# Performance work log

Measured on AMD Instinct MI355X. Metric: run time of the kernel, lower is better.

The kernel has to match this reference:

```python
import functools
import jax, jax.numpy as jnp
from jax import lax

D_MODEL = 1024
BATCH = 2
SEQ = 16384
DEPTH = 4
DEC_BATCH = 16
DEC_SEQ = 32
PAST_LEN = 2048

CHUNK = 64
Q_BLOCK = 128
MIX_WIDTH = D_MODEL
SB_WIDTH = MIX_WIDTH // 2
RET_WIDTH = MIX_WIDTH - SB_WIDTH
SB_HEAD_DIM = 64
SB_HEADS = SB_WIDTH // SB_HEAD_DIM
RET_HEAD_DIM = 128
RET_HEADS = RET_WIDTH // RET_HEAD_DIM
IN_SPLITS = (SB_WIDTH, 2 * SB_WIDTH, 3 * SB_WIDTH, 3 * SB_WIDTH + RET_WIDTH,
             3 * SB_WIDTH + 2 * RET_WIDTH, 3 * SB_WIDTH + 3 * RET_WIDTH)
IN_WIDTH = 3 * SB_WIDTH + 4 * RET_WIDTH
D_FF = ((8 * D_MODEL + 3 * 256 - 1) // (3 * 256)) * 256
N_MOD = 6
ROPE_BASE = 10000.0
EPS = 1e-6


def rms_norm(x, g):
    xf = x.astype(jnp.float32)
    y = xf * lax.rsqrt(jnp.mean(xf * xf, axis=-1, keepdims=True) + EPS)
    return (y * g.astype(jnp.float32)).astype(x.dtype)


def rotary(x, pos):
    half = x.shape[-1] // 2
    inv = ROPE_BASE ** (-jnp.arange(half, dtype=jnp.float32) / half)
    ang = pos.astype(jnp.float32)[:, None] * inv[None, :]
    cos, sin = jnp.cos(ang)[:, None, :], jnp.sin(ang)[:, None, :]
    xf = x.astype(jnp.float32)
    x1, x2 = xf[..., :half], xf[..., half:]
    return jnp.concatenate([x1 * cos - x2 * sin, x1 * sin + x2 * cos], axis=-1).astype(x.dtype)


def retention_log_decay():
    return jnp.log1p(-jnp.exp2(-5.0 - jnp.arange(RET_HEADS, dtype=jnp.float32)))


def modulation(c, w_ada, b_ada):
    mod = jax.nn.silu(c) @ w_ada + b_ada
    return tuple(m[:, None, :] for m in jnp.split(mod, N_MOD, axis=-1))


def project_heads(h, w_in, pos):
    B, T, _ = h.shape
    q_sb, k_sb, v_sb, q_r, k_r, v_r, gate = jnp.split(h @ w_in, IN_SPLITS, axis=-1)
    q_sb = q_sb.reshape(B, T, SB_HEADS, SB_HEAD_DIM)
    k_sb = k_sb.reshape(B, T, SB_HEADS, SB_HEAD_DIM)
    v_sb = v_sb.reshape(B, T, SB_HEADS, SB_HEAD_DIM)
    q_r = rotary(q_r.reshape(B, T, RET_HEADS, RET_HEAD_DIM), pos)
    k_r = rotary(k_r.reshape(B, T, RET_HEADS, RET_HEAD_DIM), pos) * (RET_HEAD_DIM ** -0.5)
    v_r = v_r.reshape(B, T, RET_HEADS, RET_HEAD_DIM)
    return q_sb, k_sb, v_sb, q_r, k_r, v_r, gate


def stick_breaking_weights(z, mask, cum):
    log_1m = jnp.where(mask, jax.nn.log_sigmoid(-z), 0.0)
    between = lax.cumsum(log_1m, axis=3, reverse=True) - log_1m + cum[..., None]
    w = jnp.where(mask, jnp.exp(jax.nn.log_sigmoid(z) + between), 0.0)
    return w, jnp.sum(log_1m, axis=3)


def stick_breaking_prompt(q, k, v):
    B, S, H, d = q.shape
    scale = d ** -0.5
    local = jnp.arange(Q_BLOCK)
    diag_mask = local[None, :] < local[:, None]

    def query_block(i):
        qi = lax.dynamic_slice_in_dim(q, i * Q_BLOCK, Q_BLOCK, axis=1)

        def cond(carry):
            return carry[0] >= 0

        def body(carry):
            j, acc, cum = carry
            kj = lax.dynamic_slice_in_dim(k, j * Q_BLOCK, Q_BLOCK, axis=1)
            vj = lax.dynamic_slice_in_dim(v, j * Q_BLOCK, Q_BLOCK, axis=1)
            z = jnp.einsum('bqhd,bkhd->bhqk', qi, kj, preferred_element_type=jnp.float32) * scale
            mask = jnp.logical_or(j < i, diag_mask)
            w, block_sum = stick_breaking_weights(z, mask, cum)
            acc = acc + jnp.einsum('bhqk,bkhd->bqhd', w, vj.astype(jnp.float32))
            return j - 1, acc, cum + block_sum

        init = (i, jnp.zeros((B, Q_BLOCK, H, d), jnp.float32),
                jnp.zeros((B, H, Q_BLOCK), jnp.float32))
        _, acc, _ = lax.while_loop(cond, body, init)
        return acc.astype(q.dtype)

    blocks = lax.map(query_block, jnp.arange(S // Q_BLOCK, dtype=jnp.int32))
    return blocks.transpose(1, 0, 2, 3, 4).reshape(B, S, H, d)


def stick_breaking_dense(q, k, v, q_pos, k_pos):
    z = jnp.einsum('bqhd,bkhd->bhqk', q, k, preferred_element_type=jnp.float32) * (q.shape[-1] ** -0.5)
    mask = k_pos[None, :] < q_pos[:, None]
    w, _ = stick_breaking_weights(z, mask, jnp.zeros(z.shape[:3], jnp.float32))
    return jnp.einsum('bhqk,bkhd->bqhd', w, v.astype(jnp.float32)).astype(q.dtype)


def retention_chunk(q, k, v, state, log_gamma):
    L = q.shape[1]
    q, k, v = (a.astype(jnp.float32) for a in (q, k, v))
    idx = jnp.arange(L, dtype=jnp.float32)
    diff = idx[:, None] - idx[None, :]
    decay = jnp.where(diff >= 0, jnp.exp(jnp.maximum(diff, 0.0)[None] * log_gamma[:, None, None]), 0.0)
    scores = jnp.einsum('blhd,bmhd->bhlm', q, k) * decay[None]
    inner = jnp.einsum('bhlm,bmhe->blhe', scores, v)
    q_decay = jnp.exp((idx + 1.0)[:, None] * log_gamma[None, :])
    cross = jnp.einsum('blhd,bhde->blhe', q, state) * q_decay[None, :, :, None]
    k_decay = jnp.exp((L - 1.0 - idx)[:, None] * log_gamma[None, :])
    new_state = (jnp.exp(L * log_gamma)[None, :, None, None] * state
                 + jnp.einsum('blhd,blhe->bhde', k * k_decay[None, :, :, None], v))
    return inner + cross, new_state


def retention_prompt(q, k, v):
    B, S, H, dk = q.shape
    dv = v.shape[-1]
    n_chunks = S // CHUNK
    log_gamma = retention_log_decay()

    def chunks(a):
        return a.reshape(B, n_chunks, CHUNK, H, a.shape[-1]).swapaxes(0, 1)

    def body(state, xs):
        o, state = retention_chunk(xs[0], xs[1], xs[2], state, log_gamma)
        return state, o

    state, o = lax.scan(body, jnp.zeros((B, H, dk, dv), jnp.float32), (chunks(q), chunks(k), chunks(v)))
    return o.swapaxes(0, 1).reshape(B, S, H, dv), state


def core_prompt(q_sb, k_sb, v_sb, q_r, k_r, v_r):
    o_sb = stick_breaking_prompt(q_sb, k_sb, v_sb)
    o_r, st = retention_prompt(q_r, k_r, v_r)
    return o_sb, o_r.astype(q_sb.dtype), (k_sb, v_sb, st.astype(q_sb.dtype))


def core_sample(cache_k, cache_v, state, q_sb, k_sb, v_sb, q_r, k_r, v_r):
    T = q_sb.shape[1]
    past = cache_k.shape[1]
    k_all = jnp.concatenate([cache_k.astype(k_sb.dtype), k_sb], axis=1)
    v_all = jnp.concatenate([cache_v.astype(v_sb.dtype), v_sb], axis=1)
    q_pos = past + jnp.arange(T)
    k_pos = jnp.arange(past + T)
    o_sb = stick_breaking_dense(q_sb, k_all, v_all, q_pos, k_pos)
    o_r, st = retention_chunk(q_r, k_r, v_r, state.astype(jnp.float32), retention_log_decay())
    return o_sb, o_r.astype(q_sb.dtype), (k_sb, v_sb, st.astype(q_sb.dtype))


def merge_heads(o_sb, o_ret, gate, g_sb, g_ret, w_out):
    B, T = o_sb.shape[:2]
    o_sb = rms_norm(o_sb.reshape(B, T, SB_WIDTH), g_sb)
    o_ret = rms_norm(o_ret, g_ret).reshape(B, T, RET_WIDTH) * jax.nn.silu(gate)
    return jnp.concatenate([o_sb, o_ret], axis=-1) @ w_out


def swiglu(h, w_ff_in, w_ff_out):
    g, u = jnp.split(h @ w_ff_in, 2, axis=-1)
    return (jax.nn.silu(g) * u) @ w_ff_out


def trunk_layer(x, c, pos, core, g_mix, g_ffn, w_ada, b_ada, w_in, g_sb, g_ret, w_out, w_ff_in, w_ff_out):
    sh1, sc1, gt1, sh2, sc2, gt2 = modulation(c, w_ada, b_ada)
    h = rms_norm(x, g_mix) * (1 + sc1) + sh1
    q_sb, k_sb, v_sb, q_r, k_r, v_r, gate = project_heads(h, w_in, pos)
    o_sb, o_ret, new_state = core(q_sb, k_sb, v_sb, q_r, k_r, v_r)
    x = x + gt1 * merge_heads(o_sb, o_ret, gate, g_sb, g_ret, w_out)
    h = rms_norm(x, g_ffn) * (1 + sc2) + sh2
    x = x + gt2 * swiglu(h, w_ff_in, w_ff_out)
    return x, new_state


def setup_inputs(seed: int = 0) -> dict:
    key = jax.random.key(seed)
    ks = jax.random.split(key, 18)

    def nrm(k, shape, s=1.0):
        return s * jax.random.normal(k, shape, jnp.float32)

    return {
        'x_prompt': nrm(ks[0], (BATCH, SEQ, D_MODEL)),
        'x_sample': nrm(ks[1], (DEC_BATCH, DEC_SEQ, D_MODEL)),
        'cache_sb_k': nrm(ks[2], (DEPTH, DEC_BATCH, PAST_LEN, SB_HEADS, SB_HEAD_DIM)),
        'cache_sb_v': nrm(ks[3], (DEPTH, DEC_BATCH, PAST_LEN, SB_HEADS, SB_HEAD_DIM)),
        'state_ret': nrm(ks[4], (DEPTH, DEC_BATCH, RET_HEADS, RET_HEAD_DIM, RET_HEAD_DIM), 0.5),
        'c_prompt': nrm(ks[5], (BATCH, D_MODEL)),
        'c_sample': nrm(ks[6], (DEC_BATCH, D_MODEL)),
        'g_norm_mix': 1.0 + nrm(ks[7], (DEPTH, D_MODEL), 0.02),
        'g_norm_ffn': 1.0 + nrm(ks[8], (DEPTH, D_MODEL), 0.02),
        'w_ada': nrm(ks[9], (DEPTH, D_MODEL, N_MOD * D_MODEL), 0.5 * D_MODEL ** -0.5),
        'b_ada': nrm(ks[10], (DEPTH, N_MOD * D_MODEL), 0.02),
        'w_in': nrm(ks[11], (DEPTH, D_MODEL, IN_WIDTH), D_MODEL ** -0.5),
        'g_sb_out': 1.0 + nrm(ks[12], (DEPTH, SB_WIDTH), 0.02),
        'g_ret_out': 1.0 + nrm(ks[13], (DEPTH, RET_HEADS, RET_HEAD_DIM), 0.02),
        'w_out': nrm(ks[14], (DEPTH, MIX_WIDTH, D_MODEL), MIX_WIDTH ** -0.5),
        'w_ff_in': nrm(ks[15], (DEPTH, D_MODEL, 2 * D_FF), D_MODEL ** -0.5),
        'w_ff_out': nrm(ks[16], (DEPTH, D_FF, D_MODEL), D_FF ** -0.5),
        'g_final': 1.0 + nrm(ks[17], (D_MODEL,), 0.02),
    }


def reference(x_prompt, x_sample, cache_sb_k, cache_sb_v, state_ret, c_prompt, c_sample,
              g_norm_mix, g_norm_ffn, w_ada, b_ada, w_in, g_sb_out, g_ret_out, w_out,
              w_ff_in, w_ff_out, g_final):
    pos_p = jnp.arange(x_prompt.shape[1])
    pos_s = cache_sb_k.shape[2] + jnp.arange(x_sample.shape[1])
    xp, xs = x_prompt, x_sample
    kp, vp, rp, ksm, vsm, rsm = [], [], [], [], [], []
    for l in range(DEPTH):
        weights = (g_norm_mix[l], g_norm_ffn[l], w_ada[l], b_ada[l], w_in[l], g_sb_out[l],
                   g_ret_out[l], w_out[l], w_ff_in[l], w_ff_out[l])
        xp, (k_new, v_new, r_new) = trunk_layer(xp, c_prompt, pos_p, core_prompt, *weights)
        kp.append(k_new)
        vp.append(v_new)
        rp.append(r_new)
        core_s = functools.partial(core_sample, cache_sb_k[l], cache_sb_v[l], state_ret[l])
        xs, (k_new, v_new, r_new) = trunk_layer(xs, c_sample, pos_s, core_s, *weights)
        ksm.append(k_new)
        vsm.append(v_new)
        rsm.append(r_new)
    y_prompt = rms_norm(xp, g_final)
    y_sample = rms_norm(xs, g_final)
    return (y_prompt, y_sample, jnp.stack(kp), jnp.stack(vp), jnp.stack(rp),
            jnp.stack(ksm), jnp.stack(vsm), jnp.stack(rsm))
```

## Files before the change

kernel.hip:

```cpp
#include <hip/hip_runtime.h>
#include <hip/hip_cooperative_groups.h>
#include <cstdio>
#include <cstdint>
namespace cg = cooperative_groups;
namespace pg8 {
#define PG8_LAS __attribute__((address_space(3)))
typedef unsigned short bf16_t;
typedef short bf16x8 __attribute__((ext_vector_type(8)));
typedef float f32x4 __attribute__((ext_vector_type(4)));
typedef unsigned u32x4 __attribute__((ext_vector_type(4)));
constexpr int BM = 256, BK = 64, HALF = 128, HTB = HALF * BK * 2  , STAGE_BYTES = 8 * HTB, NXCD = 8, WGM = 8;

__host__ __device__ __forceinline__ int lds_byte(int r, int c) { const int st = (r >> 4) * 2 + (c >> 5), rr = r & 15, cc = c & 31, ob = rr * 64 + cc * 2; return st * 1024 + (ob ^ (((ob >> 9) & 1) << 5)); }
__host__ __device__ __forceinline__ void stage_rc(int b, int& R, int& C) { const int st = b / 1024, sb = b % 1024, swz = sb ^ (((sb >> 9) & 1) << 5); R = (st >> 1) * 16 + swz / 64; C = (st & 1) * 32 + (swz % 64) / 2; }
__host__ __device__ __forceinline__ int perm32(int rho) { const int n = rho >> 4, i = rho & 15; return 8 * (i >> 2) + 4 * n + (i & 3); }

struct Unit { int pm, pn; };
struct Gemm { const bf16_t* A; const bf16_t* Bt; int M, N, K; };

struct StaticOrder {
    int nM, nN, nwg, G, c;
    __host__ __device__ void init(int M, int N, int G_, int c_) { nM = M / BM; nN = N / BM; nwg = nM * nN; G = G_; c = c_; }
    __host__ __device__ bool next(int i, Unit& u) const {
        const long L = (long)i * G + c; if (L >= nwg) return false;
// ... 142 lines not shown
                for (int m = 0; m < 4; ++m)
#pragma unroll
                    for (int n = 0; n < 2; ++n) acc[a][b][m][n] = (f32x4){0.f, 0.f, 0.f, 0.f};
        cur = nxt; cA = nA; cB = nB; ++ui;
        if constexpr (ALIGN_EPI) { if (wr == 1) PG8_BAR; }
    }
    PG8_WAIT_V(0);
    if constexpr (!ALIGN_EPI) { if (wr == 0) PG8_BAR; }
    PG8_BAR;
    if constexpr (Epi::AFTER_DRAIN) { E.fused(acc, cur, wr, wc, fr, fq, lds, wid, lane); S.done(cur); }
#undef PG8_SA
#undef PG8_SB
#undef PG8_STAGE
#undef PG8_LDA
#undef PG8_LDB
#undef PG8_MMA
#undef PG8_WAIT_V
#undef PG8_WAIT_L
#undef PG8_BAR
#undef PG8_SCHED
}
}

#define LAS __attribute__((address_space(3)))
typedef unsigned short bf16_t;
typedef short bf16x8 __attribute__((ext_vector_type(8)));
typedef float f32x4 __attribute__((ext_vector_type(4)));
typedef float f32x2 __attribute__((ext_vector_type(2)));
typedef float f32x16 __attribute__((ext_vector_type(16)));
typedef unsigned u32x4 __attribute__((ext_vector_type(4)));
typedef unsigned u32x2 __attribute__((ext_vector_type(2)));
#define MFMA32(a, b, c) __builtin_amdgcn_mfma_f32_32x32x16_bf16((a), (b), (c), 0, 0, 0)

constexpr int DM = 1024, SEQ = 16384, NBP = 2, DEPTH = 4, DB = 16, DS = 32, PAST = 2048;
constexpr int MP = NBP * SEQ, MS = DB * DS, MT = MP + MS;
constexpr int INW = 3584, DFF = 2816, NMOD = 6144, NBI = 18;
constexpr float EPS = 1e-6f;
constexpr size_t OFF_YP = 0, OFF_YS = 33554432, OFF_KP = 34078720, OFF_VP = 101187584, OFF_RP = 168296448,
                 OFF_KS = 168820736, OFF_VS = 169869312, OFF_RS = 170917888;
constexpr size_t MiB = 1u << 20;
constexpr size_t WS_MOD = 0, MOD_BYTES = 2 * MiB; constexpr size_t WS_BAR = 1802240;
constexpr size_t WS_ROPE = 2 * MiB;
constexpr size_t WS_WIN = 10 * MiB, WS_WOUT = 38 * MiB, WS_WFI = 46 * MiB, WS_WFO = 90 * MiB;
constexpr size_t WS_X = 112 * MiB;
constexpr size_t WS_H = 242 * MiB;
constexpr size_t WS_O = 307 * MiB;
constexpr size_t WS_QKV = 372 * MiB;
constexpr size_t WS_U = 600 * MiB;
constexpr size_t WS_END = 616 * MiB;
constexpr int LDS_BYTES = 147456;

struct Params { const float* in[18]; float* out; unsigned char* ws; };

__device__ __forceinline__ unsigned f2bf(float f) { unsigned u = __builtin_bit_cast(unsigned, f); return (u + 0x7fffu + ((u >> 16) & 1u)) >> 16; }
__device__ __forceinline__ unsigned pk2(float lo, float hi) { return f2bf(lo) | (f2bf(hi) << 16); }
__device__ __forceinline__ float bf2f(unsigned h) { return __builtin_bit_cast(float, h << 16); }
__device__ __forceinline__ bf16x8 pack8(f32x4 a, f32x4 b) { u32x4 p; p.x = pk2(a.x, a.y); p.y = pk2(a.z, a.w); p.z = pk2(b.x, b.y); p.w = pk2(b.z, b.w); return __builtin_bit_cast(bf16x8, p); }
__device__ __forceinline__ float wave_sum(float v) {
#pragma unroll
    for (int o = 1; o < 64; o <<= 1) v += __shfl_xor(v, o);
    return v;
}
__device__ __forceinline__ float silu_f(float x) { return x * __builtin_amdgcn_rcpf(1.f + __expf(-x)); }
__device__ __forceinline__ int batch_of(int row) { return row < MP ? (row >> 14) : 2 + ((row - MP) >> 5); }

struct EpiQKV {
    static constexpr bool PERM = true, AFTER_DRAIN = false;
    bf16_t* QKV; float* out; int layer;
    __device__ __forceinline__ void operator()(const pg8::f32x4 (&acc)[2][2][4][2], const pg8::Unit& u, int wr, int wc, int fr, int fq) const {
        const int row0 = u.pm * 256 + wr * 64 + fr, col0 = u.pn * 256 + wc * 32 + 8 * fq;
        const bool kv = (u.pn >= 2 && u.pn < 6);
        const size_t vsel = (u.pn >= 4) ? 1 : 0;
        const size_t obase = (u.pm < 128) ? OFF_KP + vsel * (OFF_VP - OFF_KP) + (size_t)layer * MP * 512 + (size_t)row0 * 512
                                          : OFF_KS + vsel * (OFF_VS - OFF_KS) + (size_t)layer * MS * 512 + (size_t)(row0 - MP) * 512;
#pragma unroll
        for (int ai = 0; ai < 2; ++ai)
#pragma unroll
            for (int m = 0; m < 4; ++m) {
                const int row = row0 + ai * 128 + m * 16;
#pragma unroll
                for (int bj = 0; bj < 2; ++bj) {
                    const int col = col0 + bj * 128;
                    const pg8::f32x4 v0 = acc[ai][bj][m][0], v1 = acc[ai][bj][m][1];
                    u32x4 w; w.x = pg8::cvt_pk_bf16(v0[0], v0[1]); w.y = pg8::cvt_pk_bf16(v0[2], v0[3]); w.z = pg8::cvt_pk_bf16(v1[0], v1[1]); w.w = pg8::cvt_pk_bf16(v1[2], v1[3]);
                    *(u32x4*)(QKV + (size_t)row * INW + col) = w;
                    if (kv) {
                        const int c = col & 511;
                        float* dst = out + obase + (size_t)(ai * 128 + m * 16) * 512 + c;
                        *(pg8::f32x4*)dst = v0; *(pg8::f32x4*)(dst + 4) = v1;
                    }
                }
                asm volatile("" ::: "memory");
            }
    }
};
struct EpiResid {
    static constexpr bool PERM = false, AFTER_DRAIN = false;
    const float* base_p; const float* base_s;
    float* X; const float* gate;
    __device__ __forceinline__ void operator()(const pg8::f32x4 (&acc)[2][2][4][2], const pg8::Unit& u, int wr, int wc, int fr, int fq) const {
        const int col0 = u.pn * 256 + wc * 32 + 4 * fq;
        const bool uni = u.pm < 128;
        pg8::f32x4 gv[4];
        { const float* gr = gate + (size_t)batch_of(u.pm * 256 + wr * 64 + fr) * NMOD;
#pragma unroll
          for (int q = 0; q < 4; ++q) gv[q] = *(const pg8::f32x4*)(gr + col0 + (q >> 1) * 128 + (q & 1) * 16); }
#pragma unroll
        for (int grp = 0; grp < 4; ++grp) {
            const int ai = grp >> 1, m0 = (grp & 1) * 2;
            pg8::f32x4 bv[2][4];
#pragma unroll
            for (int mm = 0; mm < 2; ++mm) {
                const int row = u.pm * 256 + ai * 128 + wr * 64 + (m0 + mm) * 16 + fr;
                const float* br = base_p ? (row < MP ? base_p + (size_t)row * DM : base_s + (size_t)(row - MP) * DM) : X + (size_t)row * DM;
#pragma unroll
                for (int q = 0; q < 4; ++q) bv[mm][q] = *(const pg8::f32x4*)(br + col0 + (q >> 1) * 128 + (q & 1) * 16);
            }
#pragma unroll
            for (int mm = 0; mm < 2; ++mm) {
                const int m = m0 + mm, row = u.pm * 256 + ai * 128 + wr * 64 + m * 16 + fr;
                if (!uni) { const float* gr = gate + (size_t)batch_of(row) * NMOD;
#pragma unroll
                    for (int q = 0; q < 4; ++q) gv[q] = *(const pg8::f32x4*)(gr + col0 + (q >> 1) * 128 + (q & 1) * 16); }
                float* xr = X + (size_t)row * DM;
#pragma unroll
                for (int q = 0; q < 4; ++q) { const int bj = q >> 1, n = q & 1;
                    *(pg8::f32x4*)(xr + col0 + bj * 128 + n * 16) = bv[mm][q] + gv[q] * acc[ai][bj][m][n]; }
            }
            asm volatile("" ::: "memory");
        }
    }
};
struct EpiSwiGLU {
    static constexpr bool PERM = true, AFTER_DRAIN = false;
    bf16_t* ACT;
    __device__ __forceinline__ void operator()(const pg8::f32x4 (&acc)[2][2][4][2], const pg8::Unit& u, int wr, int wc, int fr, int fq) const {
        const int col0 = u.pn * 128 + wc * 32 + 8 * fq;
#pragma unroll
        for (int ai = 0; ai < 2; ++ai)
#pragma unroll
            for (int m = 0; m < 4; ++m) {
                const int row = u.pm * 256 + ai * 128 + wr * 64 + m * 16 + fr;
                const pg8::f32x4 g0 = acc[ai][0][m][0], g1 = acc[ai][0][m][1], u0 = acc[ai][1][m][0], u1 = acc[ai][1][m][1];
                float r[8];
#pragma unroll
                for (int j = 0; j < 4; ++j) { r[j] = silu_f(g0[j]) * u0[j]; r[4 + j] = silu_f(g1[j]) * u1[j]; }
                u32x4 w; w.x = pg8::cvt_pk_bf16(r[0], r[1]); w.y = pg8::cvt_pk_bf16(r[2], r[3]); w.z = pg8::cvt_pk_bf16(r[4], r[5]); w.w = pg8::cvt_pk_bf16(r[6], r[7]);
                *(u32x4*)(ACT + (size_t)row * DFF + col0) = w;
                asm volatile("" ::: "memory");
            }
    }
};

__device__ __forceinline__ void transpose_item(const float* W, int K, int N, bf16_t* WT, LAS float* scr, int item, int lane, bool perm) {
    const int nblk = N / 32, kb = item / nblk, nb = item % nblk, k0 = 64 * kb, n0 = 32 * nb;
    int p0 = n0;
    if (perm) { if (n0 < DFF) p0 = (n0 >> 7) * 256 + (n0 & 127); else { const int n1 = n0 - DFF; p0 = (n1 >> 7) * 256 + 128 + (n1 & 127); } }
#pragma unroll 8
    for (int i = 0; i < 32; ++i) { const int kk = 2 * i + (lane >> 5); scr[kk * 33 + (lane & 31)] = W[(size_t)(k0 + kk) * N + n0 + (lane & 31)]; }
    asm volatile("s_waitcnt lgkmcnt(0)" ::: "memory"); __builtin_amdgcn_wave_barrier();
    const int c = lane & 7;
#pragma unroll
    for (int j = 0; j < 4; ++j) { const int n = (lane >> 3) + 8 * j; const LAS float* s = scr + (8 * c) * 33 + n;
        u32x4 o; o.x = pk2(s[0 * 33], s[1 * 33]); o.y = pk2(s[2 * 33], s[3 * 33]); o.z = pk2(s[4 * 33], s[5 * 33]); o.w = pk2(s[6 * 33], s[7 * 33]);
        *(u32x4*)(WT + (size_t)(p0 + n) * K + k0 + 8 * c) = o; }
    asm volatile("s_waitcnt lgkmcnt(0)" ::: "memory"); __builtin_amdgcn_wave_barrier();
}

__device__ __forceinline__ void p0_phase(const Params& P, LAS unsigned char* lds, int tid, int lane, int wave) {
    LAS float* sc = (LAS float*)lds;
    for (int i = tid; i < NBI * DM; i += 512) { const int b = i >> 10, k = i & 1023; const float c = b < 2 ? P.in[5][b * DM + k] : P.in[6][(b - 2) * DM + k]; sc[i] = silu_f(c); }
    __syncthreads();
    const int gw = blockIdx.x * 8 + wave, NGW = gridDim.x * 8;
    float* MOD = (float*)(P.ws + WS_MOD);
    for (int it = gw; it < 768; it += NGW) {
        const int l = it / 192, r = it % 192, cb = r >> 3, kc = r & 7;
        f32x4 acc[NBI];
#pragma unroll
        for (int b = 0; b < NBI; ++b) acc[b] = (f32x4){0.f, 0.f, 0.f, 0.f};
        const float* wp = P.in[9] + ((size_t)l * DM + kc * 128) * NMOD + cb * 256 + lane * 4;
        const LAS float* scp = sc + kc * 128;
#pragma unroll 4
        for (int k = 0; k < 128; ++k) { const f32x4 w = *(const f32x4*)(wp + (size_t)k * NMOD);
#pragma unroll
            for (int b = 0; b < NBI; ++b) acc[b] += scp[b * DM + k] * w; }
        if (kc == 0) { const f32x4 bv = *(const f32x4*)(P.in[10] + (size_t)l * NMOD + cb * 256 + lane * 4);
#pragma unroll
            for (int b = 0; b < NBI; ++b) acc[b] += bv; }
        float* mp = MOD + (size_t)l * NBI * NMOD + cb * 256 + lane * 4;
#pragma unroll
        for (int b = 0; b < NBI; ++b) { atomicAdd(mp + b * NMOD + 0, acc[b].x); atomicAdd(mp + b * NMOD + 1, acc[b].y); atomicAdd(mp + b * NMOD + 2, acc[b].z); atomicAdd(mp + b * NMOD + 3, acc[b].w); }
    }
    LAS float* scr = (LAS float*)(lds + 73728 + wave * 8448);
    constexpr int I_IN = 16 * 112, I_OUT = 16 * 32, I_FI = 16 * 176, I_FO = 44 * 32, I_L = I_IN + I_OUT + I_FI + I_FO;
    for (int it = gw; it < DEPTH * I_L; it += NGW) {
        const int l = it / I_L; int r = it % I_L;
        if (r < I_IN) { transpose_item(P.in[11] + (size_t)l * DM * INW, DM, INW, (bf16_t*)(P.ws + WS_WIN) + (size_t)l * INW * DM, scr, r, lane, false); continue; } r -= I_IN;
        if (r < I_OUT) { transpose_item(P.in[14] + (size_t)l * DM * DM, DM, DM, (bf16_t*)(P.ws + WS_WOUT) + (size_t)l * DM * DM, scr, r, lane, false); continue; } r -= I_OUT;
        if (r < I_FI) { transpose_item(P.in[15] + (size_t)l * DM * 2 * DFF, DM, 2 * DFF, (bf16_t*)(P.ws + WS_WFI) + (size_t)l * 2 * DFF * DM, scr, r, lane, true); continue; } r -= I_FI;
        transpose_item(P.in[16] + (size_t)l * DFF * DM, DFF, DM, (bf16_t*)(P.ws + WS_WFO) + (size_t)l * DM * DFF, scr, r, lane, false);
    }
    f32x2* ROPE = (f32x2*)(P.ws + WS_ROPE);
    for (int idx = blockIdx.x * 512 + tid; idx < SEQ * 64; idx += gridDim.x * 512) {
        const int pos = idx >> 6, i = idx & 63;
        const float inv = exp2f(-(float)i * (13.287712379549449f / 64.f));
        const float ang = (float)pos * inv;
        double rev = (double)ang * 0.15915494309189535; rev -= floor(rev);
        const float rf = (float)rev;
        ROPE[idx] = (f32x2){__builtin_amdgcn_cosf(rf), __builtin_amdgcn_sinf(rf)};
    }
}

template <bool FINAL>
__device__ __forceinline__ void norm_phase(const Params& P, int l, bool from_input, const float* gain, int sh_off, int sc_off, int lane, int wave) {
    const int gw = blockIdx.x * 8 + wave, NGW = gridDim.x * 8;
    const float* MOD = (const float*)(P.ws + WS_MOD) + (size_t)l * NBI * NMOD;
    const float* X = (const float*)(P.ws + WS_X); bf16_t* H = (bf16_t*)(P.ws + WS_H);
    f32x4 g[4];
#pragma unroll
    for (int j = 0; j < 4; ++j) g[j] = *(const f32x4*)(gain + 4 * lane + 256 * j);
    for (int m = gw; m < MT; m += NGW) {
        const float* xr = (!FINAL && from_input) ? (m < MP ? P.in[0] + (size_t)m * DM : P.in[1] + (size_t)(m - MP) * DM) : X + (size_t)m * DM;
        f32x4 v[4]; float ss = 0.f;
#pragma unroll
        for (int j = 0; j < 4; ++j) { v[j] = *(const f32x4*)(xr + 4 * lane + 256 * j); ss += (v[j].x * v[j].x + v[j].y * v[j].y) + (v[j].z * v[j].z + v[j].w * v[j].w); }
        const float rstd = rsqrtf(wave_sum(ss) * (1.f / DM) + EPS);
        if (FINAL) {
            float* o = P.out + (size_t)m * DM;
#pragma unroll
            for (int j = 0; j < 4; ++j) *(f32x4*)(o + 4 * lane + 256 * j) = v[j] * rstd * g[j];
        } else {
            const float* mr = MOD + (size_t)batch_of(m) * NMOD;
#pragma unroll
            for (int j = 0; j < 4; ++j) { const int c = 4 * lane + 256 * j;
                const f32x4 sc = *(const f32x4*)(mr + sc_off + c), sh = *(const f32x4*)(mr + sh_off + c);
                const f32x4 hh = v[j] * rstd * g[j] * (1.f + sc) + sh;
                u32x2 w; w.x = pk2(hh.x, hh.y); w.y = pk2(hh.z, hh.w);
                *(u32x2*)(H + (size_t)m * DM + c) = w; }
        }
    }
}

__device__ __forceinline__ void sb_unit(const Params& P, int l, int u, LAS unsigned char* lds, int tid, int lane, int wave) {
    const bf16_t* QKV = (const bf16_t*)(P.ws + WS_QKV);
    const int h = wave, l32 = lane & 31, hf = lane >> 5;
    const bool samp = u >= 1024;
    int qrow0, nsteps; const float* ck = nullptr; const float* cv = nullptr;
    if (!samp) { const int b = u >> 9, qb = u & 511; qrow0 = b * SEQ + qb * 32; nsteps = qb + 1; }
    else { const int bs = u - 1024; qrow0 = MP + bs * 32; nsteps = 65; ck = P.in[2] + (size_t)(l * DB + bs) * PAST * 512; cv = P.in[3] + (size_t)(l * DB + bs) * PAST * 512; }
    bf16x8 qf[4];
#pragma unroll
    for (int ks = 0; ks < 4; ++ks) qf[ks] = *(const bf16x8*)(QKV + (size_t)(qrow0 + l32) * INW + h * 64 + ks * 16 + hf * 8);
    f32x16 O0, O1;
#pragma unroll
    for (int r = 0; r < 16; ++r) { O0[r] = 0.f; O1[r] = 0.f; }
    float cum = 0.f;
    LAS unsigned char* vt = lds + 66048 + wave * 4608;
    auto issue = [&](int s, bf16x8 (&k)[4], bf16x8 (&v)[4]) {
        if (!samp || s == 0) {
            const int krow0 = samp ? qrow0 : qrow0 - s * 32;
#pragma unroll
            for (int ks = 0; ks < 4; ++ks) k[ks] = *(const bf16x8*)(QKV + (size_t)(krow0 + l32) * INW + 512 + h * 64 + ks * 16 + hf * 8);
#pragma unroll
            for (int it = 0; it < 4; ++it) { const int id = it * 64 + lane, key = id >> 3, ch = id & 7;
                v[it] = *(const bf16x8*)(QKV + (size_t)(krow0 + key) * INW + 1024 + h * 64 + ch * 8); }
        } else {
            const int kpos0 = (64 - s) * 32;
#pragma unroll
            for (int ks = 0; ks < 4; ++ks) { const float* p = ck + (size_t)(kpos0 + l32) * 512 + h * 64 + ks * 16 + hf * 8; k[ks] = pack8(*(const f32x4*)p, *(const f32x4*)(p + 4)); }
#pragma unroll
            for (int it = 0; it < 4; ++it) { const int id = it * 64 + lane, key = id >> 3, ch = id & 7;
                const float* p = cv + (size_t)(kpos0 + key) * 512 + h * 64 + ch * 8;
                v[it] = pack8(*(const f32x4*)p, *(const f32x4*)(p + 4)); }
        }
    };
    bf16x8 kf[4], vr[4];
    issue(0, kf, vr);
    for (int s = 0; s < nsteps; ++s) {
#pragma unroll
        for (int it = 0; it < 4; ++it) { const int id = it * 64 + lane, key = id >> 3, ch = id & 7; *(LAS bf16x8*)(vt + key * 144 + ch * 16) = vr[it]; }
        bf16x8 kn[4];
#pragma unroll
        for (int ks = 0; ks < 4; ++ks) kn[ks] = kf[ks];
        if (s + 1 < nsteps) issue(s + 1, kn, vr);
        asm volatile("s_waitcnt lgkmcnt(0)" ::: "memory"); __builtin_amdgcn_wave_barrier();
        f32x16 S;
#pragma unroll
        for (int r = 0; r < 16; ++r) S[r] = 0.f;
#pragma unroll
        for (int ks = 0; ks < 4; ++ks) S = MFMA32(kf[ks], qf[ks], S);
        float L[16], lb[16]; bool valid[16];
#pragma unroll
        for (int r = 0; r < 16; ++r) {
            const float z = S[r] * 0.125f;
            const float sp = fmaxf(z, 0.f) + __logf(1.f + __expf(-fabsf(z)));
            const int key = (r >> 2) * 8 + hf * 4 + (r & 3);
            valid[r] = (s != 0) || (key < l32);
            L[r] = valid[r] ? -sp : 0.f; lb[r] = z - sp;
        }
        float T[4], Pp[4];
#pragma unroll
        for (int g = 0; g < 4; ++g) { T[g] = (L[4 * g] + L[4 * g + 1]) + (L[4 * g + 2] + L[4 * g + 3]); Pp[g] = __shfl_xor(T[g], 32); }
        float later[4]; float tot = 0.f;
#pragma unroll
        for (int g = 3; g >= 0; --g) { later[g] = tot; tot += T[g] + Pp[g]; }
        float w[16];
// ... 143 lines not shown
            for (int r = 0; r < 16; ++r) { const int tl = lt * 32 + (r >> 2) * 8 + hf * 4 + (r & 3); acc[r] *= __builtin_amdgcn_exp2f((float)(tl + 1) * lg2); }
            if (wave < 4) {
                const int slt = wave >> 1, smt = wave & 1;
                f32x16 sc;
#pragma unroll
                for (int r = 0; r < 16; ++r) sc[r] = 0.f;
                if (slt >= smt) {
#pragma unroll
                    for (int ks = 0; ks < 8; ++ks) { const bf16x8 a = *(const LAS bf16x8*)(Qn + (slt * 32 + l32) * 272 + (ks * 16 + hf * 8) * 2), b = *(const LAS bf16x8*)(Kn + (smt * 32 + l32) * 272 + (ks * 16 + hf * 8) * 2); sc = MFMA32(a, b, sc); }
                }
                const int tm = smt * 32 + l32;
#pragma unroll
                for (int r = 0; r < 16; ++r) { const int tl = slt * 32 + (r >> 2) * 8 + hf * 4 + (r & 3);
                    const float p = tl >= tm ? sc[r] * __builtin_amdgcn_exp2f((float)(tl - tm) * lg2) : 0.f;
                    *(LAS unsigned short*)(Pm + tl * 144 + tm * 2) = (unsigned short)f2bf(p); }
            }
            __syncthreads();
#pragma unroll
            for (int ms = 0; ms < 4; ++ms) { const bf16x8 a = *(const LAS bf16x8*)(Pm + (lt * 32 + l32) * 144 + (ms * 16 + hf * 8) * 2), b = *(const LAS bf16x8*)(VT + (et * 32 + l32) * 144 + (((ms * 2 + hf) ^ ((et * 4 + (l32 >> 3)) & 7)) << 4)); acc = MFMA32(a, b, acc); }
#pragma unroll
            for (int r = 0; r < 16; ++r) { const int tl = lt * 32 + (r >> 2) * 8 + hf * 4 + (r & 3); of[tl * 132 + et * 32 + l32] = acc[r]; }
        }
#pragma unroll
        for (int r = 0; r < 16; ++r) { S0[r] *= gL; S1[r] *= gL; }
#pragma unroll
        for (int ts = 0; ts < 4; ++ts) {
            const int cc = ts * 2 + hf, rs = l32 >> 3;
            const bf16x8 a = *(const LAS bf16x8*)(KdT + (sdt * 32 + l32) * 144 + ((cc ^ ((sdt * 4 + rs) & 7)) << 4));
            const bf16x8 b0 = *(const LAS bf16x8*)(VT + (set0 * 32 + l32) * 144 + ((cc ^ ((set0 * 4 + rs) & 7)) << 4)), b1 = *(const LAS bf16x8*)(VT + ((set0 + 1) * 32 + l32) * 144 + ((cc ^ (((set0 + 1) * 4 + rs) & 7)) << 4));
            S0 = MFMA32(a, b0, S0); S1 = MFMA32(a, b1, S1);
        }
        if (!state_only) {
#pragma unroll
            for (int g = 0; g < 4; ++g) { const int d0 = sdt * 32 + g * 8 + hf * 4;
                u32x2 a, b; a.x = pk2(S0[4 * g], S0[4 * g + 1]); a.y = pk2(S0[4 * g + 2], S0[4 * g + 3]); b.x = pk2(S1[4 * g], S1[4 * g + 1]); b.y = pk2(S1[4 * g + 2], S1[4 * g + 3]);
                *(LAS u32x2*)(SbT + (set0 * 32 + l32) * 272 + d0 * 2) = a; *(LAS u32x2*)(SbT + ((set0 + 1) * 32 + l32) * 272 + d0 * 2) = b; }
            __syncthreads();
            const f32x2 gr = *(const f32x2*)(P.in[13] + (size_t)(l * 4 + h) * 128 + lane * 2);
#pragma unroll
            for (int rr = 0; rr < 8; ++rr) {
                const int t = wave * 8 + rr;
                if (t < L) {
                    const f32x2 v = *(const LAS f32x2*)(of + t * 132 + lane * 2);
                    const float rstd = rsqrtf(wave_sum(v.x * v.x + v.y * v.y) * (1.f / 128.f) + EPS);
                    const size_t row = (size_t)(row0 + c * 64 + t);
                    const unsigned gg = *(const unsigned*)(QKV + row * INW + 3072 + h * 128 + lane * 2);
                    const float y0 = v.x * rstd * gr.x * silu_f(bf2f(gg & 0xffffu)), y1 = v.y * rstd * gr.y * silu_f(bf2f(gg >> 16));
                    *(unsigned*)(Ob + row * DM + 512 + h * 128 + lane * 2) = pk2(y0, y1);
                }
            }
        }
        __syncthreads();
    }
    if (outst) {
        float* op = outst + (sdt * 32 + hf * 4) * 128 + set0 * 32 + l32;
#pragma unroll
        for (int r = 0; r < 16; ++r) { op[((r >> 2) * 8 + (r & 3)) * 128] = S0[r]; op[((r >> 2) * 8 + (r & 3)) * 128 + 32] = S1[r]; if ((r & 3) == 3) asm volatile("" ::: "memory"); }
    }
}


#define XB_TMO      128
#define XB_XCNT(j)  (256  + 64 * (j))
#define XB_XSUB(j)  (1280 + 64 * (j))
#define XB_XGEN(j)  (2304 + 64 * (j))
#define XB_TOP      3328
#define XB_TOPGEN   3392
#define XCD_BAR_WORDS 3456
#define XB_SPIN_CAP (1u << 18)

__device__ __forceinline__ unsigned xb_ld(unsigned* p)              { return __hip_atomic_load(p, __ATOMIC_RELAXED, __HIP_MEMORY_SCOPE_AGENT); }
__device__ __forceinline__ unsigned xb_add(unsigned* p, unsigned v) { return __hip_atomic_fetch_add(p, v, __ATOMIC_RELAXED, __HIP_MEMORY_SCOPE_AGENT); }
__device__ __forceinline__ unsigned xb_xcc_id() { return (unsigned)__builtin_amdgcn_s_getreg((3 << 11) | 20) & 0xFu; }
#define XB_SPIN(cond, bar) do { unsigned _sp = 0; while (cond) { __builtin_amdgcn_s_sleep(1); \
    if ((++_sp & 255u) == 0u) { if (xb_ld(&(bar)[XB_TMO])) break; if (_sp > XB_SPIN_CAP) { atomicAdd(&(bar)[XB_TMO], 1u); break; } } } } while (0)

struct XcdBarrier {
    unsigned* bar; unsigned x;
    volatile LAS unsigned* st;
};

__device__ __forceinline__ XcdBarrier xcd_barrier_post(unsigned* bar, volatile LAS unsigned* st) {
    XcdBarrier b; b.bar = bar; b.x = xb_xcc_id(); b.st = st;
    if (threadIdx.x == 0) (void)xb_add(&bar[XB_XCNT(b.x)], 1u);
    return b;
}
__device__ __forceinline__ void xcd_barrier_complete(unsigned* bar, unsigned x, unsigned& nloc, unsigned& nx) {
    const unsigned G = gridDim.x * gridDim.y * gridDim.z;
    unsigned sum, cnt, mine, sp = 0u;
    for (;;) {
        sum = 0u; cnt = 0u; mine = 0u;
#pragma unroll
        for (unsigned j = 0; j < 16; ++j) { const unsigned c = xb_ld(&bar[XB_XCNT(j)]); sum += c; cnt += (c > 0u) ? 1u : 0u; mine = (j == x) ? c : mine; }
        if (sum == G) break;
        __builtin_amdgcn_s_sleep(1);
        if ((++sp & 255u) == 0u) { if (xb_ld(&bar[XB_TMO])) break; if (sp > XB_SPIN_CAP) { atomicAdd(&bar[XB_TMO], 1u); break; } }
    }
    nloc = mine > 0u ? mine : 1u; nx = cnt > 0u ? cnt : 1u;
}

__device__ __forceinline__ void xcd_barrier(const XcdBarrier& b) {
    asm volatile("s_waitcnt vmcnt(0)" ::: "memory");
    __syncthreads();
    if (threadIdx.x == 0) {
        unsigned* bar = b.bar;
        __builtin_amdgcn_s_waitcnt(0);
        unsigned nloc = b.st[0], nx = b.st[1];
        if (nloc == 0u) { xcd_barrier_complete(bar, b.x, nloc, nx); b.st[0] = nloc; b.st[1] = nx; }
        const unsigned old = xb_add(&bar[XB_XSUB(b.x)], 1u);
        const unsigned gen = old / nloc;
        if (old + 1u == (gen + 1u) * nloc) {
            __builtin_amdgcn_fence(__ATOMIC_RELEASE, "agent");
            asm volatile("s_waitcnt vmcnt(0)" ::: "memory");
            const unsigned og = xb_add(&bar[XB_TOP], 1u);
            const unsigned tg = og / nx;
            if (og + 1u == (tg + 1u) * nx) xb_add(&bar[XB_TOPGEN], 1u);
            else XB_SPIN(xb_ld(&bar[XB_TOPGEN]) == tg, bar);
            __builtin_amdgcn_fence(__ATOMIC_ACQUIRE, "agent");
            xb_add(&bar[XB_XGEN(b.x)], 1u);
            asm volatile("s_waitcnt vmcnt(0)" ::: "memory");
        } else {
            XB_SPIN(xb_ld(&bar[XB_XGEN(b.x)]) == gen, bar);
            __builtin_amdgcn_fence(__ATOMIC_ACQUIRE, "agent");
            asm volatile("s_waitcnt vmcnt(0)" ::: "memory");
        }
    }
    __syncthreads();
}
__global__ void __launch_bounds__(512, 2) fwd_megakernel(Params P) {
    extern __shared__ __attribute__((aligned(16))) unsigned char lds_raw[];
    LAS unsigned char* lds = (LAS unsigned char*)lds_raw;
    cg::grid_group grid = cg::this_grid();
    int tid = threadIdx.x, lane = tid & 63, wave = __builtin_amdgcn_readfirstlane(tid >> 6);
#define REFRESH() do { tid = threadIdx.x; asm volatile("" : "+v"(tid)); lane = tid & 63; wave = __builtin_amdgcn_readfirstlane(tid >> 6); } while (0)
    const int G = gridDim.x, bx = blockIdx.x;
    bf16_t* H = (bf16_t*)(P.ws + WS_H); bf16_t* Ob = (bf16_t*)(P.ws + WS_O); bf16_t* QKV = (bf16_t*)(P.ws + WS_QKV); bf16_t* ACT = QKV;
    float* X = (float*)(P.ws + WS_X); float* U = (float*)(P.ws + WS_U);
    const float* MOD = (const float*)(P.ws + WS_MOD);

    volatile LAS unsigned* bst = (volatile LAS unsigned*)(lds + LDS_BYTES - 64);
    if (tid == 0) { bst[0] = 0u; bst[1] = 0u; }
    __syncthreads();
    const XcdBarrier xbar = xcd_barrier_post((unsigned*)(P.ws + WS_BAR), bst);
#ifndef SK_P0
    p0_phase(P, lds, tid, lane, wave);
#endif
    grid.sync(); REFRESH();
#pragma unroll 1
    for (int l = 0; l < DEPTH; ++l) {
        norm_phase<false>(P, l, l == 0, P.in[7] + (size_t)l * DM, 0, 1024, lane, wave);
        xcd_barrier(xbar); REFRESH();
#ifndef SK_G1
        {
            pg8::Gemm g{H, (const bf16_t*)(P.ws + WS_WIN) + (size_t)l * INW * DM, MT, INW, DM}; pg8::StaticOrder S; S.init(MT, INW, G, bx);
            EpiQKV E{QKV, P.out, l};
            pg8::gemm_phase<EpiQKV, pg8::StaticOrder, true, true>(lds, g, S, E);
        }
#endif
        xcd_barrier(xbar); REFRESH();
        for (int u = bx; u < 1360; u += G) {
#ifndef SK_R1
            if (u < 256) { const int bh = u >> 5, seg = u & 31, b = bh >> 2, h = bh & 3;
                ret_unit(P, l, lds, tid, lane, wave, b * SEQ + seg * 512, seg * 512, 8, 64, h, nullptr, U + (size_t)(bh * 32 + seg) * 16384, true); }
            else
#endif
#ifndef SK_RS
            if (u < 320) { const int idx = u - 256, bs = idx >> 2, h = idx & 3; const size_t so = ((size_t)(l * DB + bs) * 4 + h) * 16384;
                ret_unit(P, l, lds, tid, lane, wave, MP + bs * 32, PAST, 1, 32, h, P.in[4] + so, P.out + OFF_RS + so, false); }
            else
#endif
            {}
#ifndef SK_SB
            if (u >= 320) sb_unit(P, l, u - 320, lds, tid, lane, wave);
#endif
        }
        xcd_barrier(xbar); REFRESH();
        for (int idx = bx * 512 + tid; idx < 8 * 16384; idx += G * 512) {
            const int bh = idx >> 14, within = idx & 16383, h = bh & 3;
            const float g512 = exp2f(512.f * log2f(1.f - exp2f(-5.f - (float)h)));
            float* up = U + (size_t)bh * 32 * 16384 + within; float s = 0.f;
            for (int seg = 0; seg < 32; ++seg) { const float uu = up[(size_t)seg * 16384]; up[(size_t)seg * 16384] = s; s = g512 * s + uu; }
            P.out[OFF_RP + ((size_t)l * 8 + bh) * 16384 + within] = s;
        }
        xcd_barrier(xbar); REFRESH();
#ifndef SK_R3
        for (int u = bx; u < 256; u += G) { const int bh = u >> 5, seg = u & 31, b = bh >> 2, h = bh & 3;
            ret_unit(P, l, lds, tid, lane, wave, b * SEQ + seg * 512, seg * 512, 8, 64, h, U + (size_t)(bh * 32 + seg) * 16384, nullptr, false); }
#endif
        xcd_barrier(xbar); REFRESH();
#ifndef SK_G2
        {
            pg8::Gemm g{Ob, (const bf16_t*)(P.ws + WS_WOUT) + (size_t)l * DM * DM, MT, DM, DM}; pg8::StaticOrder S; S.init(MT, DM, G, bx);
            EpiResid E{l == 0 ? P.in[0] : nullptr, l == 0 ? P.in[1] : nullptr, X, MOD + (size_t)l * NBI * NMOD + 2048};
            pg8::gemm_phase<EpiResid, pg8::StaticOrder, true, true>(lds, g, S, E);
        }
#endif
        xcd_barrier(xbar); REFRESH();
        norm_phase<false>(P, l, false, P.in[8] + (size_t)l * DM, 3072, 4096, lane, wave);
        xcd_barrier(xbar); REFRESH();
#ifndef SK_G3
        {
            pg8::Gemm g{H, (const bf16_t*)(P.ws + WS_WFI) + (size_t)l * 2 * DFF * DM, MT, 2 * DFF, DM}; pg8::StaticOrder S; S.init(MT, 2 * DFF, G, bx);
            EpiSwiGLU E{ACT};
            pg8::gemm_phase<EpiSwiGLU, pg8::StaticOrder, true, true>(lds, g, S, E);
        }
#endif
        xcd_barrier(xbar); REFRESH();
#ifndef SK_G4
        {
            pg8::Gemm g{ACT, (const bf16_t*)(P.ws + WS_WFO) + (size_t)l * DM * DFF, MT, DM, DFF}; pg8::StaticOrder S; S.init(MT, DM, G, bx);
            EpiResid E{nullptr, nullptr, X, MOD + (size_t)l * NBI * NMOD + 5120};
            pg8::gemm_phase<EpiResid, pg8::StaticOrder, true, true>(lds, g, S, E);
        }
#endif
        xcd_barrier(xbar); REFRESH();
    }
    norm_phase<true>(P, 0, false, P.in[17], 0, 0, lane, wave);
}

extern "C" void kernel_launch(void* const* d_in, const int* in_sizes, int n_in, void* d_out, int out_size, void* d_ws, size_t ws_size, hipStream_t stream) {
    static int grid = 0;
    if (grid == 0) {
        if (n_in != 18 || ws_size < WS_END) { fprintf(stderr, "kernel_launch: unexpected n_in %d / ws_size %zu\n", n_in, ws_size); grid = -1; return; }
        int dev = 0, cus = 0, per_cu = 0;
        (void)hipGetDevice(&dev); (void)hipDeviceGetAttribute(&cus, hipDeviceAttributeMultiprocessorCount, dev);
        if (hipFuncSetAttribute((const void*)fwd_megakernel, hipFuncAttributeMaxDynamicSharedMemorySize, LDS_BYTES) != hipSuccess) { fprintf(stderr, "kernel_launch: hipFuncSetAttribute failed\n"); grid = -1; return; }
        (void)hipOccupancyMaxActiveBlocksPerMultiprocessor(&per_cu, (const void*)fwd_megakernel, 512, LDS_BYTES);
        (void)hipGetLastError();
        if (per_cu < 1) { fprintf(stderr, "kernel_launch: occupancy query says %d blocks per CU\n", per_cu); per_cu = 1; }
        grid = cus;
    }
    if (grid < 0) return;
    (void)hipMemsetAsync((char*)d_ws + WS_MOD, 0, MOD_BYTES, stream);
    Params p{};
    for (int i = 0; i < 18; ++i) p.in[i] = (const float*)d_in[i];
    p.out = (float*)d_out; p.ws = (unsigned char*)d_ws;
    void* args[] = {&p};
    hipError_t e = hipLaunchCooperativeKernel((const void*)fwd_megakernel, dim3(grid), dim3(512), args, LDS_BYTES, stream);
    if (e != hipSuccess) fprintf(stderr, "cooperative launch failed: %s (grid %d)\n", hipGetErrorString(e), grid);
}
```

Baseline: 5.708 ms.

## Split sample-row GEMM tail into split-K skinny GEMM phase

The four per-layer GEMMs now run the big 256-row tiled path only over the prompt rows (MP). The 512 sample rows are handled by a new split-K skinny GEMM in which each of 8 waves computes a K-slice with 32x32 MFMAs and the partial sums are reduced through LDS, with matching epilogues. This aims to remove padded or poorly balanced 256-row tiles for the small decode batch and to spread its work across all blocks. In exchange it adds an LDS reduction, extra __syncthreads, and B-matrix rows reloaded per row block without LDS staging.

After: 5.622 ms. No clear change (-1.5%).

```diff
diff --git a/kernel.hip b/kernel.hip
--- a/kernel.hip
+++ b/kernel.hip
@@ -318,6 +318,71 @@
     }
 };
 
+
+template <int NKS  , int UNR, class Epi>
+__device__ __forceinline__ void sgemm_phase(LAS unsigned char* lds, const bf16_t* A  , int lda, const bf16_t* Bt, int K, int ncb,
+                                            int tid, int lane, int wave, const Epi& E) {
+    const int l32 = lane & 31, hf = lane >> 5;
+    LAS float* red = (LAS float*)lds;
+    const int kw0 = wave * NKS * 16 + hf * 8;
+    for (int it = blockIdx.x; it < 16 * ncb; it += gridDim.x) {
+        const int rb = it & 15, cb = it >> 4;
+        int n0, n1; E.cols(cb, n0, n1);
+        const bf16_t* ap = A + (size_t)(rb * 32 + l32) * lda + kw0;
+        const bf16_t* b0p = Bt + (size_t)(n0 + l32) * K + kw0;
+        const bf16_t* b1p = Bt + (size_t)(n1 + l32) * K + kw0;
+        f32x16 c0, c1;
+#pragma unroll
+        for (int r = 0; r < 16; ++r) { c0[r] = 0.f; c1[r] = 0.f; }
+#pragma unroll 1
+        for (int kb = 0; kb < NKS; kb += UNR) {
+            bf16x8 a[UNR], b0[UNR], b1[UNR];
+#pragma unroll
+            for (int j = 0; j < UNR; ++j) { a[j] = *(const bf16x8*)(ap + (kb + j) * 16); b0[j] = *(const bf16x8*)(b0p + (kb + j) * 16); b1[j] = *(const bf16x8*)(b1p + (kb + j) * 16); }
+#pragma unroll
+            for (int j = 0; j < UNR; ++j) { c0 = MFMA32(a[j], b0[j], c0); c1 = MFMA32(a[j], b1[j], c1); }
+        }
+        LAS float* rw = red + wave * 2176;
+#pragma unroll
+        for (int r = 0; r < 16; ++r) { const int row = (r >> 2) * 8 + hf * 4 + (r & 3); rw[row * 34 + l32] = c0[r]; rw[1088 + row * 34 + l32] = c1[r]; }
+        __syncthreads();
+        {
+            const int row = tid >> 4, cc = (tid & 15) * 2;
+            f32x2 g = {0.f, 0.f}, u = {0.f, 0.f};
+#pragma unroll
+            for (int w = 0; w < 8; ++w) { g += *(const LAS f32x2*)(red + w * 2176 + row * 34 + cc); u += *(const LAS f32x2*)(red + w * 2176 + 1088 + row * 34 + cc); }
+            E(rb * 32 + row, n0 + cc, n1 + cc, g, u);
+        }
+        __syncthreads();
+    }
+}
+struct SEpiQKV {
+    bf16_t* QKV; float* out; int layer;
+    __device__ __forceinline__ void cols(int cb, int& n0, int& n1) const { n0 = cb * 64; n1 = n0 + 32; }
+    __device__ __forceinline__ void emit(int r, int c, f32x2 v) const {
+        *(unsigned*)(QKV + (size_t)(MP + r) * INW + c) = pk2(v.x, v.y);
+        if (c >= 512 && c < 1536) { const size_t off = (c < 1024 ? OFF_KS : OFF_VS) + ((size_t)layer * MS + r) * 512 + (c & 511); *(f32x2*)(out + off) = v; }
+    }
+    __device__ __forceinline__ void operator()(int r, int c0, int c1, f32x2 g, f32x2 u) const { emit(r, c0, g); emit(r, c1, u); }
+};
+struct SEpiResid {
+    const float* base; float* Xs; const float* gate;
+    __device__ __forceinline__ void cols(int cb, int& n0, int& n1) const { n0 = cb * 64; n1 = n0 + 32; }
+    __device__ __forceinline__ void operator()(int r, int c0, int c1, f32x2 g, f32x2 u) const {
+        const float* gp = gate + (size_t)(2 + (r >> 5)) * NMOD; const float* bp = base + (size_t)r * DM; float* xp = Xs + (size_t)r * DM;
+        const f32x2 x0 = *(const f32x2*)(bp + c0) + *(const f32x2*)(gp + c0) * g, x1 = *(const f32x2*)(bp + c1) + *(const f32x2*)(gp + c1) * u;
+        *(f32x2*)(xp + c0) = x0; *(f32x2*)(xp + c1) = x1;
+    }
+};
+struct SEpiSwiGLU {
+    bf16_t* ACT;
+    __device__ __forceinline__ void cols(int cb, int& n0, int& n1) const { n0 = (cb >> 2) * 256 + (cb & 3) * 32; n1 = n0 + 128; }
+    __device__ __forceinline__ void operator()(int r, int c0, int c1, f32x2 g, f32x2 u) const {
+        const int col = (c0 >> 8) * 128 + (c0 & 127);
+        *(unsigned*)(ACT + (size_t)(MP + r) * DFF + col) = pk2(silu_f(g.x) * u.x, silu_f(g.y) * u.y);
+    }
+};
+
 __device__ __forceinline__ void transpose_item(const float* W, int K, int N, bf16_t* WT, LAS float* scr, int item, int lane, bool perm) {
     const int nblk = N / 32, kb = item / nblk, nb = item % nblk, k0 = 64 * kb, n0 = 32 * nb;
     int p0 = n0;
@@ -767,9 +832,11 @@
         xcd_barrier(xbar); REFRESH();
 #ifndef SK_G1
         {
-            pg8::Gemm g{H, (const bf16_t*)(P.ws + WS_WIN) + (size_t)l * INW * DM, MT, INW, DM}; pg8::StaticOrder S; S.init(MT, INW, G, bx);
+            pg8::Gemm g{H, (const bf16_t*)(P.ws + WS_WIN) + (size_t)l * INW * DM, MP, INW, DM}; pg8::StaticOrder S; S.init(MP, INW, G, bx);
             EpiQKV E{QKV, P.out, l};
             pg8::gemm_phase<EpiQKV, pg8::StaticOrder, true, true>(lds, g, S, E);
+            SEpiQKV SE{QKV, P.out, l};
+            sgemm_phase<8, 8, SEpiQKV>(lds, H + (size_t)MP * DM, DM, g.Bt, DM, INW / 64, tid, lane, wave, SE);
         }
 #endif
         xcd_barrier(xbar); REFRESH();
@@ -805,9 +872,11 @@
         xcd_barrier(xbar); REFRESH();
 #ifndef SK_G2
         {
-            pg8::Gemm g{Ob, (const bf16_t*)(P.ws + WS_WOUT) + (size_t)l * DM * DM, MT, DM, DM}; pg8::StaticOrder S; S.init(MT, DM, G, bx);
+            pg8::Gemm g{Ob, (const bf16_t*)(P.ws + WS_WOUT) + (size_t)l * DM * DM, MP, DM, DM}; pg8::StaticOrder S; S.init(MP, DM, G, bx);
             EpiResid E{l == 0 ? P.in[0] : nullptr, l == 0 ? P.in[1] : nullptr, X, MOD + (size_t)l * NBI * NMOD + 2048};
             pg8::gemm_phase<EpiResid, pg8::StaticOrder, true, true>(lds, g, S, E);
+            SEpiResid SE{l == 0 ? P.in[1] : X + (size_t)MP * DM, X + (size_t)MP * DM, MOD + (size_t)l * NBI * NMOD + 2048};
+            sgemm_phase<8, 8, SEpiResid>(lds, Ob + (size_t)MP * DM, DM, g.Bt, DM, DM / 64, tid, lane, wave, SE);
         }
 #endif
         xcd_barrier(xbar); REFRESH();
@@ -815,17 +884,21 @@
         xcd_barrier(xbar); REFRESH();
 #ifndef SK_G3
         {
-            pg8::Gemm g{H, (const bf16_t*)(P.ws + WS_WFI) + (size_t)l * 2 * DFF * DM, MT, 2 * DFF, DM}; pg8::StaticOrder S; S.init(MT, 2 * DFF, G, bx);
+            pg8::Gemm g{H, (const bf16_t*)(P.ws + WS_WFI) + (size_t)l * 2 * DFF * DM, MP, 2 * DFF, DM}; pg8::StaticOrder S; S.init(MP, 2 * DFF, G, bx);
             EpiSwiGLU E{ACT};
             pg8::gemm_phase<EpiSwiGLU, pg8::StaticOrder, true, true>(lds, g, S, E);
+            SEpiSwiGLU SE{ACT};
+            sgemm_phase<8, 8, SEpiSwiGLU>(lds, H + (size_t)MP * DM, DM, g.Bt, DM, (2 * DFF / 256) * 4, tid, lane, wave, SE);
         }
 #endif
         xcd_barrier(xbar); REFRESH();
 #ifndef SK_G4
         {
-            pg8::Gemm g{ACT, (const bf16_t*)(P.ws + WS_WFO) + (size_t)l * DM * DFF, MT, DM, DFF}; pg8::StaticOrder S; S.init(MT, DM, G, bx);
+            pg8::Gemm g{ACT, (const bf16_t*)(P.ws + WS_WFO) + (size_t)l * DM * DFF, MP, DM, DFF}; pg8::StaticOrder S; S.init(MP, DM, G, bx);
             EpiResid E{nullptr, nullptr, X, MOD + (size_t)l * NBI * NMOD + 5120};
             pg8::gemm_phase<EpiResid, pg8::StaticOrder, true, true>(lds, g, S, E);
+            SEpiResid SE{X + (size_t)MP * DM, X + (size_t)MP * DM, MOD + (size_t)l * NBI * NMOD + 5120};
+            sgemm_phase<22, 11, SEpiResid>(lds, ACT + (size_t)MP * DFF, DFF, g.Bt, DFF, DM / 64, tid, lane, wave, SE);
         }
 #endif
         xcd_barrier(xbar); REFRESH();
```
